# Performance work log

Hardware: AMD Instinct MI355X
Metric: run time of the kernel (lower is better)

## Reference

```python
import math
import jax
import jax.numpy as jnp
from jax import lax
import numpy as np

D_MODEL = 1024
BATCH = 8
SEQ = 2048
DEPTH = 4

CTX_LEN = 256
GRID_W = 64
D_A = 512
H_A = 8
HD_A = D_A // H_A
H_B = 4
DK_B = 128
DV_B = 128
D_B = H_B * DV_B
H_C = 4
DK_C = 128
DV_C = 128
D_C = H_C * DV_C
D_MIX = D_A + D_B + D_C
CONV_W = 4
CONV_PAD = 2
CHUNK_B = 64
CHUNK_C = 16
RG_C = 8.0
EPS = 1e-6
SPLIT_SIZES = (D_A, D_A, 2 * H_B * DK_B + D_B, 2 * H_B, 2 * H_B, D_B,
               H_C * DK_C, 2 * H_C * DK_C, H_C * DV_C, D_C)
N_IN = sum(SPLIT_SIZES)


def rms_norm(x, w):
    xf = x.astype(jnp.float32)
    y = xf * lax.rsqrt(jnp.mean(xf * xf, axis=-1, keepdims=True) + EPS)
    return (y * w.astype(jnp.float32)).astype(x.dtype)


def l2norm(x):
    xf = x.astype(jnp.float32)
    return xf * lax.rsqrt(jnp.sum(xf * xf, axis=-1, keepdims=True) + EPS)


def _rev(a):
    return jnp.flip(a, axis=1)


def dw_conv(x, w):
    return lax.conv_general_dilated(
        x, w[:, None, :].astype(x.dtype), window_strides=(1,),
        padding=[(CONV_PAD, CONV_W - 1 - CONV_PAD)],
        dimension_numbers=('NWC', 'WIO', 'NWC'), feature_group_count=x.shape[-1])


def _to_chunks(x, chunk):
    bsz, t_len = x.shape[:2]
    x = x.reshape((bsz, t_len // chunk, chunk) + x.shape[2:])
    return jnp.moveaxis(x, 3, 2)


def _from_chunks(x):
    x = jnp.moveaxis(x, 2, 3)
    return x.reshape((x.shape[0], x.shape[1] * x.shape[2]) + x.shape[3:])


def to_col_major(u, rows):
    bsz, t_len, d = u.shape
    return u.reshape(bsz, rows, GRID_W, d).transpose(0, 2, 1, 3).reshape(bsz, t_len, d)


def from_col_major(u, rows):
    bsz, t_len, d = u.shape
    return u.reshape(bsz, GRID_W, rows, d).transpose(0, 2, 1, 3).reshape(bsz, t_len, d)


def rglru(x, w_r, b_r, w_i, b_i, lam, h0):
    bsz, t_len, _ = x.shape
    xf = x.astype(jnp.float32)
    xh = xf.reshape(bsz, t_len, H_A, HD_A)
    r = jax.nn.sigmoid(jnp.einsum('bthi,hij->bthj', xh, w_r.astype(jnp.float32)).reshape(bsz, t_len, D_A) + b_r)
    i = jax.nn.sigmoid(jnp.einsum('bthi,hij->bthj', xh, w_i.astype(jnp.float32)).reshape(bsz, t_len, D_A) + b_i)
    log_a = -RG_C * r * jax.nn.softplus(-lam.astype(jnp.float32))
    a = jnp.exp(log_a)
    u = jnp.sqrt(-jnp.expm1(2.0 * log_a)) * (i * xf)

    def combine(lhs, rhs):
        a1, u1 = lhs
        a2, u2 = rhs
        return a1 * a2, a2 * u1 + u2

    a_cum, h = lax.associative_scan(combine, (a, u), axis=1)
    h = h + a_cum * h0[:, None, :]
    return h, h[:, -1]


def gated_delta_chunked(q, k, v, g, beta, s0):
    f32 = jnp.float32
    q = _to_chunks(q.astype(f32) * DK_B ** -0.5, CHUNK_B)
    k = _to_chunks(k.astype(f32), CHUNK_B)
    v = _to_chunks(v.astype(f32), CHUNK_B)
    g = jnp.cumsum(_to_chunks(g.astype(f32), CHUNK_B), axis=-1)
    beta = _to_chunks(beta.astype(f32), CHUNK_B)
    idx = jnp.arange(CHUNK_B)
    causal = idx[:, None] >= idx[None, :]
    strict = idx[:, None] > idx[None, :]
    decay = jnp.exp(jnp.where(causal, g[..., :, None] - g[..., None, :], -jnp.inf))
    kb = k * beta[..., None]
    a_int = jnp.where(strict, jnp.einsum('bnhcd,bnhsd->bnhcs', kb, k) * decay, 0.0)
    eye = jnp.eye(CHUNK_B, dtype=f32)
    t_inv = lax.linalg.triangular_solve(eye + a_int, jnp.broadcast_to(eye, a_int.shape),
                                        left_side=True, lower=True, unit_diagonal=True)
    u = jnp.einsum('bnhcs,bnhse->bnhce', t_inv, v * beta[..., None])
    w = jnp.einsum('bnhcs,bnhsd->bnhcd', t_inv, kb * jnp.exp(g)[..., None])
    qk = jnp.einsum('bnhcd,bnhsd->bnhcs', q, k) * decay
    q_dec = q * jnp.exp(g)[..., None]
    g_last = g[..., -1]
    k_dec = k * jnp.exp(g_last[..., None] - g)[..., None]

    def step(s, inp):
        qk_n, u_n, w_n, q_n, k_n, gl_n = inp
        v_new = u_n - jnp.einsum('bhcd,bhde->bhce', w_n, s)
        o = jnp.einsum('bhcd,bhde->bhce', q_n, s) + jnp.einsum('bhcs,bhse->bhce', qk_n, v_new)
        s = s * jnp.exp(gl_n)[..., None, None] + jnp.einsum('bhcd,bhce->bhde', k_n, v_new)
        return s, o

    xs = tuple(jnp.moveaxis(t, 1, 0) for t in (qk, u, w, q_dec, k_dec, g_last))
    s_fin, o = lax.scan(step, s0, xs)
    return _from_chunks(jnp.moveaxis(o, 0, 1)), s_fin


def gla_chunked(q, k, v, log_f, s0):
    f32 = jnp.float32
    q = _to_chunks(q.astype(f32), CHUNK_C)
    k = _to_chunks(k.astype(f32), CHUNK_C)
    v = _to_chunks(v.astype(f32), CHUNK_C)
    b = jnp.cumsum(_to_chunks(log_f.astype(f32), CHUNK_C), axis=-2)
    idx = jnp.arange(CHUNK_C)
    causal = idx[:, None] >= idx[None, :]
    dec = jnp.exp(jnp.where(causal[:, :, None], b[..., :, None, :] - b[..., None, :, :], -jnp.inf))
    scores = jnp.einsum('bnhcd,bnhsd,bnhcsd->bnhcs', q, k, dec)
    o_intra = jnp.einsum('bnhcs,bnhse->bnhce', scores, v)
    b_last = b[..., -1, :]
    q_dec = q * jnp.exp(b)
    k_dec = k * jnp.exp(b_last[..., None, :] - b)
    upd = jnp.einsum('bnhcd,bnhce->bnhde', k_dec, v)

    def step(s, inp):
        dec_n, upd_n = inp
        return s * dec_n[..., None] + upd_n, s

    s_fin, s_start = lax.scan(step, s0, (jnp.moveaxis(jnp.exp(b_last), 1, 0), jnp.moveaxis(upd, 1, 0)))
    o_inter = jnp.einsum('bnhcd,nbhde->bnhce', q_dec, s_start)
    return _from_chunks(o_intra + o_inter), s_fin


def mixer_core(u, w_in_l, conv_a_w_l, conv_a_b_l, rg_w_r_l, rg_b_r_l, rg_w_i_l, rg_b_i_l, rg_lam_l,
               conv_b_w_l, a_log_l, dt_bias_l, lb_l, init):
    bsz, t_len, _ = u.shape
    f32 = jnp.float32
    z = jnp.einsum('btd,dn->btn', u, w_in_l)
    xa, ga, qkv, a_lg, b_lg, gb, qc, fc, ic, gc = jnp.split(z, np.cumsum(SPLIT_SIZES)[:-1].tolist(), axis=-1)
    a_f0, a_b0, b_f0, b_b0, c_f0, c_b0 = init
    xa = dw_conv(xa, conv_a_w_l) + conv_a_b_l
    ha_f, a_f1 = rglru(xa, rg_w_r_l[0], rg_b_r_l[0], rg_w_i_l[0], rg_b_i_l[0], rg_lam_l[0], a_f0)
    ha_b, a_b1 = rglru(_rev(xa), rg_w_r_l[1], rg_b_r_l[1], rg_w_i_l[1], rg_b_i_l[1], rg_lam_l[1], a_b0)
    ya = ha_f + _rev(ha_b)
    qkv = jax.nn.silu(dw_conv(qkv, conv_b_w_l))
    qb, kb, vb = jnp.split(qkv, [H_B * DK_B, 2 * H_B * DK_B], axis=-1)
    qb = l2norm(qb.reshape(bsz, t_len, H_B, DK_B))
    kb = l2norm(kb.reshape(bsz, t_len, H_B, DK_B))
    vb = vb.reshape(bsz, t_len, H_B, DV_B)
    g = -jnp.exp(a_log_l) * jax.nn.softplus(a_lg.reshape(bsz, t_len, 2, H_B).astype(f32) + dt_bias_l)
    beta = jax.nn.sigmoid(b_lg.reshape(bsz, t_len, 2, H_B).astype(f32))
    ob_f, b_f1 = gated_delta_chunked(qb, kb, vb, g[:, :, 0], beta[:, :, 0], b_f0)
    ob_b, b_b1 = gated_delta_chunked(_rev(qb), _rev(kb), _rev(vb), _rev(g[:, :, 1]), _rev(beta[:, :, 1]), b_b0)
    ob = ob_f + _rev(ob_b)
    qc = jax.nn.silu(qc).reshape(bsz, t_len, H_C, DK_C)
    ic = ic.reshape(bsz, t_len, H_C, DV_C)
    fg = lb_l + (1.0 - lb_l) * jax.nn.sigmoid(fc.reshape(bsz, t_len, 2, H_C * DK_C).astype(f32))
    kc = (1.0 - fg).reshape(bsz, t_len, 2, H_C, DK_C)
    log_f = jnp.log(fg).reshape(bsz, t_len, 2, H_C, DK_C)
    oc_f, c_f1 = gla_chunked(qc, kc[:, :, 0], ic, log_f[:, :, 0], c_f0)
    oc_b, c_b1 = gla_chunked(_rev(qc), _rev(kc[:, :, 1]), _rev(ic), _rev(log_f[:, :, 1]), c_b0)
    oc = oc_f + _rev(oc_b)
    dt = u.dtype
    core = (ya.astype(dt), ga, ob.astype(dt), gb, oc.astype(dt), gc)
    states = (a_f1, a_b1, b_f1, b_b1, c_f1, c_b1)
    return core, states


def merge(core, gdn_norm_l, hg_norm_l):
    ya, ga, ob, gb, oc, gc = core
    bsz, t_len = ya.shape[:2]
    yb = rms_norm(ob, gdn_norm_l).reshape(bsz, t_len, D_B)
    yc = rms_norm(oc, hg_norm_l).reshape(bsz, t_len, D_C)
    return jnp.concatenate([ya * jax.nn.silu(ga), yb * jax.nn.silu(gb), yc * jax.nn.silu(gc)], axis=-1)


def setup_inputs(seed: int = 0) -> dict:
    key = jax.random.key(seed)
    ks = jax.random.split(key, 24)
    f32 = jnp.float32

    def nrm(k, shape, s):
        return jax.random.normal(k, shape, f32) * s

    a8 = jax.random.uniform(ks[11], (DEPTH, 2, D_A), f32, 0.9, 0.999)
    sig = a8 ** (1.0 / RG_C)
    rg_lam = jnp.log(sig) - jnp.log1p(-sig)
    a_log = jnp.log(jax.random.uniform(ks[13], (DEPTH, 2, H_B), f32, 1.0, 16.0))
    dt = jnp.exp(jax.random.uniform(ks[14], (DEPTH, 2, H_B), f32, math.log(1e-3), math.log(1e-1)))
    dt_bias = dt + jnp.log(-jnp.expm1(-dt))
    return {
        'x': nrm(ks[0], (BATCH, SEQ, D_MODEL), 1.0),
        'c': nrm(ks[1], (BATCH, D_MODEL), 1.0),
        'ctx': nrm(ks[2], (BATCH, CTX_LEN, D_MODEL), 1.0),
        'c_ctx': nrm(ks[3], (D_MODEL,), 1.0),
        'w_ada': nrm(ks[4], (DEPTH, D_MODEL, 3 * D_MODEL), 0.5 * D_MODEL ** -0.5),
        'b_ada': nrm(ks[5], (DEPTH, 3 * D_MODEL), 0.02),
        'norm_pre': 1.0 + nrm(ks[6], (DEPTH, D_MODEL), 0.02),
        'norm_post': 1.0 + nrm(ks[7], (DEPTH, D_MODEL), 0.02),
        'w_in': nrm(ks[8], (DEPTH, D_MODEL, N_IN), D_MODEL ** -0.5),
        'conv_a_w': nrm(ks[9], (DEPTH, CONV_W, D_A), CONV_W ** -0.5),
        'conv_a_b': nrm(ks[10], (DEPTH, D_A), 0.02),
        'rg_w_r': nrm(ks[12], (DEPTH, 2, H_A, HD_A, HD_A), HD_A ** -0.5),
        'rg_b_r': nrm(ks[15], (DEPTH, 2, D_A), 0.1),
        'rg_w_i': nrm(ks[16], (DEPTH, 2, H_A, HD_A, HD_A), HD_A ** -0.5),
        'rg_b_i': nrm(ks[17], (DEPTH, 2, D_A), 0.1),
        'rg_lam': rg_lam,
        'conv_b_w': nrm(ks[18], (DEPTH, CONV_W, 2 * H_B * DK_B + D_B), CONV_W ** -0.5),
        'gdn_a_log': a_log,
        'gdn_dt_bias': dt_bias,
        'gdn_norm': 1.0 + nrm(ks[19], (DEPTH, DV_B), 0.02),
        'hg_lb': nrm(ks[20], (DEPTH, 2, H_C * DK_C), 0.1),
        'hg_norm': 1.0 + nrm(ks[21], (DEPTH, DV_C), 0.02),
        'w_out': nrm(ks[22], (DEPTH, D_MIX, D_MODEL), D_MIX ** -0.5),
    }


def reference(x, c, ctx, c_ctx, w_ada, b_ada, norm_pre, norm_post, w_in, conv_a_w, conv_a_b,
              rg_w_r, rg_b_r, rg_w_i, rg_b_i, rg_lam, conv_b_w, gdn_a_log, gdn_dt_bias, gdn_norm,
              hg_lb, hg_norm, w_out):
    f32 = jnp.float32
    bsz, t_len, _ = x.shape
    rows = t_len // GRID_W
    lb_w = jax.nn.softmax(hg_lb.astype(f32), axis=0)
# ... rest of the reference not shown
```

## Files before the change

### kernel.hip

```cpp
#include <hip/hip_runtime.h>
#include <hip/hip_cooperative_groups.h>
#include <cstdio>
namespace cg = cooperative_groups;

typedef __attribute__((ext_vector_type(8))) short bf16x8;
typedef __attribute__((ext_vector_type(4))) float f32x4;
typedef unsigned short u16;
#define DEV __device__ __forceinline__

constexpr int DM = 1024, TL = 2048, TCX = 256, TS = 2304, GB = 4, GR = GB * TS, NG = 2;
constexpr int NZ = 5760, DEPTH = 4;
constexpr int C_XA = 0, C_Q = 512, C_K = 1024, C_V = 1536, C_QC = 2048, C_F0 = 2560, C_IC = 3584,
              C_GA = 4096, C_GB = 4608, C_GC = 5120, C_AB = 5632;
constexpr int NCH = GR / 64;
constexpr float EPS = 1e-6f;
constexpr int WPB = 2;

constexpr size_t al256(size_t x) { return (x + 255) & ~(size_t)255; }
constexpr size_t O_WTIN = 0;
constexpr size_t O_WTOUT = O_WTIN + al256((size_t)DEPTH * NZ * 1024 * 2);
constexpr size_t O_WGT = O_WTOUT + al256((size_t)DEPTH * 1024 * 1536 * 2);
constexpr size_t O_MOD = O_WGT + al256((size_t)DEPTH * 2 * 2 * 8 * 4096 * 2);
constexpr size_t O_LBS = O_MOD + al256((size_t)DEPTH * 9 * 3072 * 4);
constexpr size_t O_HC = O_LBS + al256((size_t)DEPTH * 1024 * 4);
constexpr size_t O_Z = O_HC + al256((size_t)GB * TCX * 1024 * 4);
constexpr size_t O_ZT = O_Z + al256((size_t)GR * NZ * 2);
constexpr size_t O_AB = O_ZT + al256((size_t)512 * GR * 2);
constexpr size_t O_BSH = O_AB + al256((size_t)GR * 16 * 4);
constexpr size_t BSH_ONE = (size_t)GR * 512 * 2;
constexpr size_t O_BIT = O_BSH + al256(4 * BSH_ONE);
constexpr size_t BIT_SZ = 17408;
constexpr size_t O_CREC = O_BIT + al256((size_t)NCH * 4 * 2 * BIT_SZ);
constexpr size_t CREC_SZ = 33280;
constexpr size_t O_OB = O_CREC + al256((size_t)NCH * 4 * 2 * CREC_SZ);
constexpr size_t O_OC = O_OB + al256((size_t)2 * GR * 512 * 2);
constexpr size_t O_AP = O_OC + al256((size_t)2 * GR * 512 * 2);
constexpr size_t O_AH = O_AP + al256((size_t)NCH * 2 * 512 * 4);
constexpr size_t O_ACAR = O_AH + al256((size_t)NCH * 2 * 512 * 4);
constexpr size_t O_ALA = O_ACAR + al256((size_t)NCH * 2 * 512 * 4);
constexpr size_t O_AU = O_ALA + al256((size_t)2 * GR * 512 * 2);
constexpr size_t O_BAR = O_AU + al256((size_t)2 * GR * 512 * 2);
constexpr size_t WS_TOTAL = O_BAR + al256(3456 * 4);

constexpr int LDS_BYTES = 73728;
#ifndef REP_A
#define REP_A 1
#endif
#ifndef REP_G
#define REP_G 1
#endif
#ifndef REP_M
#define REP_M 1
#endif

struct P {
  const float *x, *c, *ctx, *c_ctx, *w_ada, *b_ada, *norm_pre, *norm_post, *w_in, *conv_a_w, *conv_a_b, *rg_w_r,
      *rg_b_r, *rg_w_i, *rg_b_i, *rg_lam, *conv_b_w, *gdn_a_log, *gdn_dt_bias, *gdn_norm, *hg_lb, *hg_norm, *w_out;
  float* out;
  char* ws;
};

DEV int opq(int x) { asm volatile("" : "+v"(x)); return x; }
DEV int opqs(int x) { asm volatile("" : "+s"(x)); return x; }
typedef __attribute__((ext_vector_type(2))) __bf16 bf16x2_t;
typedef __attribute__((ext_vector_type(2))) float f32x2_t;
DEV u16 f2bf(float f) { __bf16 r = (__bf16)f; return __builtin_bit_cast(u16, r); }
DEV float bf2f(u16 h) { return __uint_as_float(((unsigned)h) << 16); }
DEV unsigned pk2(float a, float b) { f32x2_t v = {a, b}; bf16x2_t r = __builtin_convertvector(v, bf16x2_t); return __builtin_bit_cast(unsigned, r); }
DEV float sigm(float x) { return __builtin_amdgcn_rcpf(1.f + __expf(-x)); }
DEV float silu(float x) { return x * __builtin_amdgcn_rcpf(1.f + __expf(-x)); }
DEV float softplus(float x) { return x > 20.f ? x : log1pf(__expf(x)); }
DEV f32x4 mfma(bf16x8 a, bf16x8 b, f32x4 c) { return __builtin_amdgcn_mfma_f32_16x16x32_bf16(a, b, c, 0, 0, 0); }
DEV bf16x8 ld8(const u16* p) { return *reinterpret_cast<const bf16x8*>(p); }
DEV int lat_map(int l, int t) { return (l & 1) ? ((t & 63) * 32 + (t >> 6)) : t; }
DEV int orig_col(int n) {
  if (n < 512) return n;
  if (n < 2048) return n + 512;
  if (n < 4096) return n + 1040;
  if (n < 4608) return n - 4096 + 512;
  if (n < 5120) return n - 4608 + 2576;
  if (n < 5632) return n + 16;
  if (n < 5648) return n - 5632 + 2560;
  return -1;
}
DEV float zval(const u16* z, int rb, int cp, int n, int col) {
  if (cp < 0 && (n == 0 || n == 4)) return 0.f;
  if (cp > 63 && (n == 3 || n == 35)) return 0.f;
  return bf2f(z[(size_t)(rb + cp) * NZ + col]);
}

DEV void ph0_ada(const P& p, int item, char* smem) {
  float* sc = (float*)smem;
  float* red = (float*)(smem + 36864);
  const int tid = threadIdx.x, lane = tid & 63, wv = tid >> 6;
  for (int i = tid; i < 9 * 1024; i += 256) {
    int v = i >> 10, d = i & 1023;
    float cv = (v < 8) ? p.c[v * 1024 + d] : p.c_ctx[d];
    sc[i] = silu(cv);
  }
  __syncthreads();
  const int col = item * 64 + lane;
  const int l = col / 3072, e = col % 3072;
  const float* w = p.w_ada + (size_t)l * 1024 * 3072 + e + (size_t)(256 * wv) * 3072;
  const float* scw = sc + 256 * wv;
  float acc[9];
#pragma unroll
  for (int i = 0; i < 9; ++i) acc[i] = 0.f;
  for (int d = 0; d < 256; d += 16) {
    float wr[16];
#pragma unroll
    for (int k = 0; k < 16; ++k) wr[k] = w[(size_t)(d + k) * 3072];
#pragma unroll
    for (int k = 0; k < 16; ++k)
#pragma unroll
      for (int i = 0; i < 9; ++i) acc[i] += scw[i * 1024 + d + k] * wr[k];
  }
#pragma unroll
  for (int i = 0; i < 9; ++i) red[(wv * 9 + i) * 64 + lane] = acc[i];
  __syncthreads();
  float* mod = (float*)(p.ws + O_MOD);
  for (int idx = tid; idx < 9 * 64; idx += 256) {
    int i = idx >> 6, ln = idx & 63;
    float sum = red[(0 * 9 + i) * 64 + ln] + red[(1 * 9 + i) * 64 + ln] + red[(2 * 9 + i) * 64 + ln] + red[(3 * 9 + i) * 64 + ln];
    int cc = item * 64 + ln, l2 = cc / 3072, e2 = cc % 3072;
    mod[((size_t)l2 * 9 + i) * 3072 + e2] = sum + p.b_ada[l2 * 3072 + e2];
  }
  __syncthreads();
}
DEV void tconv_tile(const float* src, int lds_, u16* dst, int ldd, int k0, int n0, bool mapcol, char* smem) {
  float* t = (float*)smem;
  const int tid = threadIdx.x, nn = tid & 63, kq = tid >> 6;
  const int n = n0 + nn;
  const int sn0 = mapcol ? orig_col(n) : n;
  const float msk = (sn0 >= 0) ? 1.f : 0.f;
  const int sn = sn0 >= 0 ? sn0 : 0;
  float v[16];
#pragma unroll
  for (int k = 0; k < 16; ++k) v[k] = src[(size_t)(k0 + kq + 4 * k) * lds_ + sn];
#pragma unroll
  for (int k = 0; k < 16; ++k) t[(kq + 4 * k) * 65 + nn] = v[k] * msk;
  __syncthreads();
  {
    const int kk = tid & 63, nq = tid >> 6;
#pragma unroll
    for (int k = 0; k < 16; ++k) {
      int n2 = nq + 4 * k;
      dst[(size_t)(n0 + n2) * ldd + k0 + kk] = f2bf(t[kk * 65 + n2]);
    }
  }
  __syncthreads();
}
DEV void phase0(const P& p, char* smem) {
  const int n_ada = 192, n_in = DEPTH * 16 * 90, n_out = DEPTH * 24 * 16, n_g = 128, n_lb = 4;
  const int total = n_ada + n_in + n_out + n_g + n_lb;
  for (int it = blockIdx.x; it < total; it += gridDim.x) {
    int i = it;
    if (i < n_ada) { ph0_ada(p, i, smem); continue; }
    i -= n_ada;
    if (i < n_in) {
      int l = i / 1440, r = i % 1440, kt = r / 90, nt = r % 90;
      tconv_tile(p.w_in + (size_t)l * 1024 * 5648, 5648, (u16*)(p.ws + O_WTIN) + (size_t)l * NZ * 1024, 1024, kt * 64,
                 nt * 64, true, smem);
      continue;
    }
    i -= n_in;
    if (i < n_out) {
      int l = i / 384, r = i % 384, kt = r / 16, nt = r % 16;
      tconv_tile(p.w_out + (size_t)l * 1536 * 1024, 1024, (u16*)(p.ws + O_WTOUT) + (size_t)l * 1024 * 1536, 1536,
                 kt * 64, nt * 64, false, smem);
      continue;
    }
    i -= n_out;
    if (i < n_g) {
      int h = i & 7, gate = (i >> 3) & 1, dir = (i >> 4) & 1, l = i >> 5;
      const float* src = (gate ? p.rg_w_i : p.rg_w_r) + ((size_t)(l * 2 + dir) * 8 + h) * 4096;
      tconv_tile(src, 64, (u16*)(p.ws + O_WGT) + (size_t)i * 4096, 64, 0, 0, false, smem);
      continue;
    }
    i -= n_g;
    {
      int j = i * 256 + threadIdx.x;
      float v[4], mx = -1e30f;
      for (int l = 0; l < 4; ++l) { v[l] = p.hg_lb[l * 1024 + j]; mx = fmaxf(mx, v[l]); }
      float s = 0.f;
      for (int l = 0; l < 4; ++l) { v[l] = __expf(v[l] - mx); s += v[l]; }
      float* lbs = (float*)(p.ws + O_LBS);
      float cum = 0.f;
      for (int l = 0; l < 4; ++l) {
        if (l > 0) cum += v[l] / s;
        lbs[l * 1024 + j] = cum;
      }
    }
  }
}

// ... 290 lines not shown
        }
      } else {
#pragma unroll
        for (int k = 15; k >= 0; --k) {
          int c = 16 * seg + k;
          st = av[c * 64 + sj] * st + uv[c * 64 + sj];
          yacc[k] += st;
        }
      }
    }
    __syncthreads();
  }
  if (mode == 1) {
#pragma unroll
    for (int k = 0; k < 16; ++k) {
      size_t zi = (size_t)(rb + 16 * seg + k) * NZ + C_GA + sch;
      float gate = bf2f(z[zi]);
      z[zi] = f2bf(yacc[k] * silu(gate));
    }
  }
}

DEV void a_fin(const P& p, int l, int item, char* smem) {
  float* segP = (float*)smem;
  float* segH = segP + 512;
  const int tid = opq(threadIdx.x), seg = tid >> 6, sj = tid & 63;
  const int cgk = item >> 3, hA = item & 7, rb = cgk * 64, sch = hA * 64 + sj;
  u16* z = (u16*)(p.ws + O_Z);
  const u16* ALA = (const u16*)(p.ws + O_ALA);
  const u16* AU = (const u16*)(p.ws + O_AU);
  u16 lab[2][16], ub[2][16], gt[16];
#pragma unroll
  for (int dir = 0; dir < 2; ++dir)
#pragma unroll
    for (int k = 0; k < 16; ++k) {
      size_t gi = ((size_t)dir * GR + rb + 16 * seg + k) * 512 + sch;
      lab[dir][k] = ALA[gi];
      ub[dir][k] = AU[gi];
    }
#pragma unroll
  for (int k = 0; k < 16; ++k) gt[k] = z[(size_t)(rb + 16 * seg + k) * NZ + C_GA + sch];
  float car0 = ((const float*)(p.ws + O_ACAR))[((size_t)cgk * 2 + 0) * 512 + sch];
  float car1 = ((const float*)(p.ws + O_ACAR))[((size_t)cgk * 2 + 1) * 512 + sch];
  float af[2][16];
#pragma unroll
  for (int dir = 0; dir < 2; ++dir) {
    float ls = 0.f, H = 0.f;
#pragma unroll
    for (int kk = 0; kk < 16; ++kk) {
      const int k = dir ? 15 - kk : kk;
      float la_ = bf2f(lab[dir][k]);
      float a = __expf(la_);
      af[dir][k] = a;
      H = a * H + bf2f(ub[dir][k]);
      ls += la_;
    }
    segP[(dir * 4 + seg) * 64 + sj] = __expf(ls);
    segH[(dir * 4 + seg) * 64 + sj] = H;
  }
  __syncthreads();
  float yacc[16];
#pragma unroll
  for (int k = 0; k < 16; ++k) yacc[k] = 0.f;
#pragma unroll
  for (int dir = 0; dir < 2; ++dir) {
    float st = dir ? car1 : car0;
    const int nbefore = dir ? 3 - seg : seg;
    for (int q = 0; q < nbefore; ++q) {
      int sg = dir ? 3 - q : q;
      st = segP[(dir * 4 + sg) * 64 + sj] * st + segH[(dir * 4 + sg) * 64 + sj];
    }
#pragma unroll
    for (int kk = 0; kk < 16; ++kk) {
      const int k = dir ? 15 - kk : kk;
      st = af[dir][k] * st + bf2f(ub[dir][k]);
      yacc[k] += st;
    }
  }
#pragma unroll
  for (int k = 0; k < 16; ++k)
    z[(size_t)(rb + 16 * seg + k) * NZ + C_GA + sch] = f2bf(yacc[k] * silu(bf2f(gt[k])));
  __syncthreads();
}

DEV void a_fin2(const P& p, int l, int item, char* smem) {
  float* segP = (float*)smem;
  float* segH = segP + 1024;
  const int tid = opq(threadIdx.x), sg = tid >> 5, cp = tid & 31;
  const int cgk = item >> 3, hA = item & 7, rb = cgk * 64, sch = hA * 64 + 2 * cp;
  u16* z = (u16*)(p.ws + O_Z);
  const u16* ALA = (const u16*)(p.ws + O_ALA);
  const u16* AU = (const u16*)(p.ws + O_AU);
  unsigned lab[2][8], ub[2][8], gt[8];
#pragma unroll
  for (int dir = 0; dir < 2; ++dir)
#pragma unroll
    for (int k = 0; k < 8; ++k) {
      size_t gi = ((size_t)dir * GR + rb + 8 * sg + k) * 512 + sch;
      lab[dir][k] = *(const unsigned*)(ALA + gi);
      ub[dir][k] = *(const unsigned*)(AU + gi);
    }
#pragma unroll
  for (int k = 0; k < 8; ++k) gt[k] = *(const unsigned*)(z + (size_t)(rb + 8 * sg + k) * NZ + C_GA + sch);
  const float2 car0 = *(const float2*)((const float*)(p.ws + O_ACAR) + ((size_t)cgk * 2 + 0) * 512 + sch);
  const float2 car1 = *(const float2*)((const float*)(p.ws + O_ACAR) + ((size_t)cgk * 2 + 1) * 512 + sch);
  float af[2][8][2];
#pragma unroll
  for (int dir = 0; dir < 2; ++dir) {
    float ls0 = 0.f, ls1 = 0.f, H0 = 0.f, H1 = 0.f;
#pragma unroll
    for (int kk = 0; kk < 8; ++kk) {
      const int k = dir ? 7 - kk : kk;
      float l0 = bf2f((u16)(lab[dir][k] & 0xffff)), l1 = bf2f((u16)(lab[dir][k] >> 16));
      float a0 = __expf(l0), a1 = __expf(l1);
      af[dir][k][0] = a0; af[dir][k][1] = a1;
      H0 = a0 * H0 + bf2f((u16)(ub[dir][k] & 0xffff));
      H1 = a1 * H1 + bf2f((u16)(ub[dir][k] >> 16));
      ls0 += l0; ls1 += l1;
    }
    *(float2*)(segP + (dir * 8 + sg) * 64 + 2 * cp) = make_float2(__expf(ls0), __expf(ls1));
    *(float2*)(segH + (dir * 8 + sg) * 64 + 2 * cp) = make_float2(H0, H1);
  }
  __syncthreads();
  float y0[8], y1[8];
#pragma unroll
  for (int k = 0; k < 8; ++k) { y0[k] = 0.f; y1[k] = 0.f; }
#pragma unroll
  for (int dir = 0; dir < 2; ++dir) {
    float s0 = dir ? car1.x : car0.x, s1 = dir ? car1.y : car0.y;
    const int nbefore = dir ? 7 - sg : sg;
    for (int q = 0; q < nbefore; ++q) {
      int sq = dir ? 7 - q : q;
      float2 pp = *(const float2*)(segP + (dir * 8 + sq) * 64 + 2 * cp);
      float2 hh = *(const float2*)(segH + (dir * 8 + sq) * 64 + 2 * cp);
      s0 = pp.x * s0 + hh.x;
      s1 = pp.y * s1 + hh.y;
    }
#pragma unroll
    for (int kk = 0; kk < 8; ++kk) {
      const int k = dir ? 7 - kk : kk;
      s0 = af[dir][k][0] * s0 + bf2f((u16)(ub[dir][k] & 0xffff));
      s1 = af[dir][k][1] * s1 + bf2f((u16)(ub[dir][k] >> 16));
      y0[k] += s0; y1[k] += s1;
    }
  }
#pragma unroll
  for (int k = 0; k < 8; ++k) {
    float g0 = bf2f((u16)(gt[k] & 0xffff)), g1 = bf2f((u16)(gt[k] >> 16));
    *(unsigned*)(z + (size_t)(rb + 8 * sg + k) * NZ + C_GA + sch) = pk2(y0[k] * silu(g0), y1[k] * silu(g1));
  }
  __syncthreads();
}

DEV void a_carry(const P& p, int item) {
  int t = item * 256 + threadIdx.x;
  int ch = t & 511, dir = (t >> 9) & 1, lb = t >> 10;
  const float* AP = (const float*)(p.ws + O_AP);
  const float* AH = (const float*)(p.ws + O_AH);
  float* AC = (float*)(p.ws + O_ACAR);
  float st = 0.f;
  float pv[36], hv[36];
#pragma unroll
  for (int j = 0; j < 36; ++j) {
    int n = dir ? (j < 4 ? 3 - j : 39 - j) : j;
    size_t idx = ((size_t)(lb * 36 + n) * 2 + dir) * 512 + ch;
    pv[j] = AP[idx];
    hv[j] = AH[idx];
  }
#pragma unroll
  for (int j = 0; j < 36; ++j) {
    int n = dir ? (j < 4 ? 3 - j : 39 - j) : j;
    size_t idx = ((size_t)(lb * 36 + n) * 2 + dir) * 512 + ch;
    AC[idx] = st;
    st = pv[j] * st + hv[j];
  }
}

DEV void b_local(const P& p, int l, int item, char* smem) {
  u16* qs = (u16*)smem;
  u16* ks = qs + 64 * 136;
  float* Am = (float*)(smem + 34816);
  float* gc = (float*)(smem + 34816 + 32768);
  float* bt = gc + 128;
  const int tid = opq(threadIdx.x), lane = tid & 63, w = tid >> 6, fr = lane & 15, fq = lane >> 4;
  const int cgk = item >> 2, h = item & 3, n = cgk % 36, rb = cgk * 64;
  const u16* z = (const u16*)(p.ws + O_Z);
  u16* qn = (u16*)(p.ws + O_BSH);
  u16* kn = qn + (size_t)GR * 512;
  u16* vb = kn + (size_t)GR * 512;
  u16* knT = vb + (size_t)GR * 512;
  const float* ab = (const float*)(p.ws + O_AB);
  {
    u16* Tt = (u16*)Am;
    uint4 st[5];
#define BL_TLOAD(which)                                                                                  \
  _Pragma("unroll") for (int k = 0; k < 5; ++k) {                                                        \
    int idx = tid + 256 * k, row = idx >> 4, seg = idx & 15, cp = row - 2;                               \
    bool ok = (idx < 1072) && !((cp < 0 && (n == 0 || n == 4)) || (cp > 63 && (n == 3 || n == 35)));    \
    st[k] = make_uint4(0u, 0u, 0u, 0u);                                                                  \
    if (ok) st[k] = *(const uint4*)(z + (size_t)(rb + cp) * NZ + C_Q + (which)*512 + h * 128 + seg * 8); \
  }
    BL_TLOAD(0)
#pragma unroll
    for (int which = 0; which < 3; ++which) {
#pragma unroll
      for (int k = 0; k < 5; ++k) {
        int idx = tid + 256 * k, row = idx >> 4, seg = idx & 15;
        if (idx < 1072) *(uint4*)(Tt + row * 136 + seg * 8) = st[k];
      }
      __syncthreads();
      if (which < 2) { BL_TLOAD(which + 1) }
      float cw[2][4];
#pragma unroll
      for (int hh = 0; hh < 2; ++hh)
#pragma unroll
        for (int tap = 0; tap < 4; ++tap)
          cw[hh][tap] = p.conv_b_w[(size_t)(l * 4 + tap) * 1536 + which * 512 + h * 128 + lane + 64 * hh];
#pragma unroll 4
      for (int c = w; c < 64; c += 4) {
        float v[2];
#pragma unroll
        for (int hh = 0; hh < 2; ++hh) {
          int d = lane + 64 * hh;
          float a = 0.f;
#pragma unroll
          for (int tap = 0; tap < 4; ++tap) a += cw[hh][tap] * bf2f(Tt[(c + tap) * 136 + d]);
          v[hh] = silu(a);
        }
        float rs = 1.f;
        if (which < 2) {
          float sq = v[0] * v[0] + v[1] * v[1];
#pragma unroll
          for (int off = 32; off; off >>= 1) sq += __shfl_xor(sq, off);
          rs = rsqrtf(sq + EPS) * (which == 0 ? 0.08838834764831845f : 1.f);
        }
#pragma unroll
        for (int hh = 0; hh < 2; ++hh) {
          int d = lane + 64 * hh;
          u16 ob = f2bf(v[hh] * rs);
          size_t gi = (size_t)(rb + c) * 512 + h * 128 + d;
          if (which == 0) { qs[c * 136 + d] = ob; qn[gi] = ob; }
          else if (which == 1) { ks[c * 136 + d] = ob; kn[gi] = ob; }
          else vb[gi] = ob;
        }
      }
      __syncthreads();
    }
  }
  if (w < 2) {
    int dir = w, i = lane, c = dir ? 63 - i : i;
    float al = ab[(size_t)(rb + c) * 16 + dir * 4 + h], bl = ab[(size_t)(rb + c) * 16 + 8 + dir * 4 + h];
    float g = -__expf(p.gdn_a_log[(l * 2 + dir) * 4 + h]) * softplus(al + p.gdn_dt_bias[(l * 2 + dir) * 4 + h]);
#pragma unroll
    for (int off = 1; off < 64; off <<= 1) {
      float v = __shfl_up(g, off);
      if (lane >= off) g += v;
    }
    gc[dir * 64 + i] = g;
    bt[dir * 64 + i] = sigm(bl);
  }
  __syncthreads();
  for (int idx = tid; idx < 1024; idx += 256) {
    int d = idx >> 3, c8 = idx & 7;
    uint4 pk;
    pk.x = (unsigned)ks[(c8 * 8 + 0) * 136 + d] | ((unsigned)ks[(c8 * 8 + 1) * 136 + d] << 16);
    pk.y = (unsigned)ks[(c8 * 8 + 2) * 136 + d] | ((unsigned)ks[(c8 * 8 + 3) * 136 + d] << 16);
    pk.z = (unsigned)ks[(c8 * 8 + 4) * 136 + d] | ((unsigned)ks[(c8 * 8 + 5) * 136 + d] << 16);
    pk.w = (unsigned)ks[(c8 * 8 + 6) * 136 + d] | ((unsigned)ks[(c8 * 8 + 7) * 136 + d] << 16);
    *(uint4*)(knT + ((size_t)(cgk * 4 + h) * 128 + d) * 64 + c8 * 8) = pk;
  }
  for (int dir = 0; dir < 2; ++dir) {
    char* rec = p.ws + O_BIT + ((size_t)(cgk * 4 + h) * 2 + dir) * BIT_SZ;
    u16* QKm = (u16*)rec + 4096;
    float* scal = (float*)(rec + 16384);
    int irow = 16 * w + fr, ci = dir ? 63 - irow : irow;
    bf16x8 ak[4], aq[4];
#pragma unroll
    for (int s = 0; s < 4; ++s) { ak[s] = ld8(ks + ci * 136 + 32 * s + 8 * fq); aq[s] = ld8(qs + ci * 136 + 32 * s + 8 * fq); }
#pragma unroll
    for (int nt = 0; nt < 4; ++nt) {
      int jcol = 16 * nt + fr, cj = dir ? 63 - jcol : jcol;
      f32x4 kk = {0.f, 0.f, 0.f, 0.f}, qk = {0.f, 0.f, 0.f, 0.f};
#pragma unroll
      for (int s = 0; s < 4; ++s) {
        bf16x8 b = ld8(ks + cj * 136 + 32 * s + 8 * fq);
        kk = mfma(ak[s], b, kk);
        qk = mfma(aq[s], b, qk);
      }
      float gj = gc[dir * 64 + jcol];
#pragma unroll
      for (int r = 0; r < 4; ++r) {
        int i = 16 * w + 4 * fq + r;
        float dec = (jcol <= i) ? __expf(gc[dir * 64 + i] - gj) : 0.f;
        Am[(dir * 64 + i) * 64 + jcol] = (jcol < i) ? bt[dir * 64 + i] * kk[r] * dec : 0.f;
        QKm[i * 64 + jcol] = f2bf(qk[r] * dec);
      }
    }
    if (tid < 64) {
      float gl = gc[dir * 64 + 63], gi = gc[dir * 64 + tid];
      scal[tid] = __expf(gi);
      scal[64 + tid] = bt[dir * 64 + tid];
      scal[128 + tid] = __expf(gl - gi);
      if (tid == 0) scal[192] = __expf(gl);
    }
  }
  __syncthreads();
  if (w < 2) {
    int dir = w, col = lane;
    u16* Tinv = (u16*)(p.ws + O_BIT + ((size_t)(cgk * 4 + h) * 2 + dir) * BIT_SZ);
    const float* Ad = Am + dir * 4096;
    float T[64];
#pragma unroll
    for (int i = 0; i < 64; ++i) {
      float s = (i == col) ? 1.f : 0.f;
#pragma unroll
      for (int j = 0; j < i; ++j) s -= Ad[i * 64 + j] * T[j];
      T[i] = s;
      Tinv[i * 64 + col] = f2bf(s);
      __builtin_amdgcn_sched_barrier(0);
    }
  }
  __syncthreads();
}

DEV void b_seq(const P& p, int bitem, char* smem) {
  const int tid = opq(threadIdx.x), lane = tid & 63, w = tid >> 6, fr = lane & 15, fq = lane >> 4;
  const bool active = w < WPB;
// ... 779 lines not shown
#pragma unroll
        for (unsigned j = 0; j < 16; ++j) { const unsigned c = xb_ld(&bar[XB_XCNT(j)]); sum += c; cnt += (c > 0u) ? 1u : 0u; mine = (j == x) ? c : mine; }
        if (sum == G) break;
        __builtin_amdgcn_s_sleep(1);
        if ((++sp & 255u) == 0u) { if (xb_ld(&bar[XB_TMO])) break; if (sp > XB_SPIN_CAP) { atomicAdd(&bar[XB_TMO], 1u); break; } }
    }
    nloc = mine > 0u ? mine : 1u; nx = cnt > 0u ? cnt : 1u;
}

__device__ __forceinline__ void xcd_barrier(const XcdBarrier& b) {
    asm volatile("s_waitcnt vmcnt(0)" ::: "memory");
    __syncthreads();
    if (threadIdx.x == 0) {
        unsigned* bar = b.bar;
        __builtin_amdgcn_s_waitcnt(0);
        unsigned nloc = b.st[0], nx = b.st[1];
        if (nloc == 0u) { xcd_barrier_complete(bar, b.x, nloc, nx); b.st[0] = nloc; b.st[1] = nx; }
        const unsigned old = xb_add(&bar[XB_XSUB(b.x)], 1u);
        const unsigned gen = old / nloc;
        if (old + 1u == (gen + 1u) * nloc) {
            __builtin_amdgcn_fence(__ATOMIC_RELEASE, "agent");
            asm volatile("s_waitcnt vmcnt(0)" ::: "memory");
            const unsigned og = xb_add(&bar[XB_TOP], 1u);
            const unsigned tg = og / nx;
            if (og + 1u == (tg + 1u) * nx) xb_add(&bar[XB_TOPGEN], 1u);
            else XB_SPIN(xb_ld(&bar[XB_TOPGEN]) == tg, bar);
            __builtin_amdgcn_fence(__ATOMIC_ACQUIRE, "agent");
            xb_add(&bar[XB_XGEN(b.x)], 1u);
            asm volatile("s_waitcnt vmcnt(0)" ::: "memory");
        } else {
            XB_SPIN(xb_ld(&bar[XB_XGEN(b.x)]) == gen, bar);
            __builtin_amdgcn_fence(__ATOMIC_ACQUIRE, "agent");
            asm volatile("s_waitcnt vmcnt(0)" ::: "memory");
        }
    }
    __syncthreads();
}


#ifdef NO_G0
#define XG0(x)
#else
#define XG0(x) x
#endif
#ifdef NO_G1
#define XG1(x)
#else
#define XG1(x) x
#endif
#ifdef NO_BC
#define XBC(x)
#else
#define XBC(x) x
#endif
#ifdef NO_AC
#define XAC(x)
#else
#define XAC(x) x
#endif
#ifdef NO_P0
#define XP0(x)
#else
#define XP0(x) x
#endif
#ifdef NO_R
#define XR(x)
#else
#define XR(x) x
#endif
#ifdef NO_BL
#define XBL(x)
#else
#define XBL(x) x
#endif
#ifdef NO_CL
#define XCL(x)
#else
#define XCL(x) x
#endif
#ifdef NO_A0
#define XA0(x)
#else
#define XA0(x) x
#endif
#ifdef NO_A1
#define XA1(x)
#else
#define XA1(x) x
#endif
#ifdef NO_BS
#define XBS(x)
#else
#define XBS(x) x
#endif
#ifdef NO_CS
#define XCS(x)
#else
#define XCS(x) x
#endif
__global__ void __launch_bounds__(256, 2) fwd_mega(P p) {
  extern __shared__ __attribute__((aligned(16))) char smem[];
  cg::grid_group grid = cg::this_grid();
  const int G = gridDim.x;
  __shared__ uint4 xb_words;
  if (threadIdx.x == 0) xb_words = make_uint4(0u, 0u, 0u, 0u);
  __syncthreads();
  XcdBarrier xb = xcd_barrier_post((unsigned*)(p.ws + O_BAR), (volatile LAS unsigned*)&xb_words);
  XP0(phase0(p, smem));
  if (p.ws == nullptr) grid.sync();
  xcd_barrier(xb);
  u16* z = (u16*)(p.ws + O_Z);
  u16* zT = (u16*)(p.ws + O_ZT);
  float* ab = (float*)(p.ws + O_AB);
  float* o = (float*)(p.ws + O_BSH);
  const u16* u = (const u16*)(p.ws + O_BIT);
  for (int g = 0; g < NG; ++g) {
    XR(phaseR(p, g, 0));
    xcd_barrier(xb);
    for (int l = 0; l < DEPTH; ++l) {
      for (int rep = 0; rep < REP_G; ++rep) {
        const u16* Bt = (const u16*)(p.ws + O_WTIN) + (size_t)l * NZ * 1024;
        if ((G & 7) == 0) {
          const int x = blockIdx.x & 7, bl = blockIdx.x >> 3, nbl = G >> 3;
          for (int q = bl; q < 9 * 45; q += nbl) { XG0(gemm_tile<0>(u, 1024, Bt, 1024, 9 * x + q % 9, q / 9, z, zT, ab, o, smem)); }
        } else {
          for (int t = blockIdx.x; t < 72 * 45; t += G) { XG0(gemm_tile<0>(u, 1024, Bt, 1024, t % 72, t / 72, z, zT, ab, o, smem)); }
        }
      }
      xcd_barrier(xb);
      for (int rep2 = 0; rep2 < REP_M; ++rep2) {
      for (int rep3 = 0; rep3 < REP_A; ++rep3) {
        if (rep3) xcd_barrier(xb);
        const int nb = NCH * 4, nc = NCH * 4, na = NCH * 8;
        if (G == 512) {
          const int bx = blockIdx.x;
          XCL(c_local2(p, l, bx, smem));
          if (bx < 64) { XCL(c_local2(p, l, 512 + bx, smem)); }
          XBL(b_local(p, l, bx, smem));
          if (bx >= 64 && bx < 128) { XBL(b_local(p, l, 448 + bx, smem)); }
          if (bx < 128) { XA0(a_item(p, l, bx, 0, smem)); }
          else {
            for (int t = 128 + (bx - 128); t < na; t += 384) { XA0(a_item(p, l, t, 0, smem)); }
          }
        } else {
          for (int t = blockIdx.x; t < nb + nc + na; t += G) {
            if (t < nc) { XCL(c_local2(p, l, t, smem)); }
            else if (t < nb + nc) { XBL(b_local(p, l, t - nc, smem)); }
            else { XA0(a_item(p, l, t - nb - nc, 0, smem)); }
          }
        }
      }
      xcd_barrier(xb);
      {
        for (int t = blockIdx.x; t < 256 + 16; t += G) {
          if (t < 128) { XBS(b_seq2(p, t, smem)); }
          else if (t < 256) { XCS(c_seq2(p, t - 128, smem)); }
          else { XAC(a_carry(p, t - 256)); }
        }
      }
      xcd_barrier(xb);
      }
      {
        const int na = NCH * 8, nm = GR / 8;
        for (int t = blockIdx.x; t < na + nm; t += G) {
          if (t < na) { XA1(a_fin2(p, l, t, smem)); }
          else { XBC(bc_merge(p, l, t - na)); }
        }
      }
      xcd_barrier(xb);
      for (int rep = 0; rep < REP_G; ++rep) {
        const u16* Bt = (const u16*)(p.ws + O_WTOUT) + (size_t)l * 1024 * 1536;
        if (l == DEPTH - 1) {
          for (int t = blockIdx.x; t < 64 * 8; t += G) {
            const int q = t % 64, rt = (q >> 4) * 18 + 2 + (q & 15);
            XG1(gemm_tile<1>(z + C_GA, NZ, Bt, 1536, rt, t / 64, z, zT, ab, o, smem));
          }
        } else {
          for (int t = blockIdx.x; t < 72 * 8; t += G) { XG1(gemm_tile<1>(z + C_GA, NZ, Bt, 1536, t % 72, t / 72, z, zT, ab, o, smem)); }
        }
      }
      xcd_barrier(xb);
      XR(phaseR(p, g, l + 1));
      if (l + 1 < DEPTH) xcd_barrier(xb);
    }
  }
}

extern "C" void kernel_launch(void* const* d_in, const int* in_sizes, int n_in, void* d_out, int out_size, void* d_ws,
                              size_t ws_size, hipStream_t stream) {
  static int grid_blocks = 0;
  if (!grid_blocks) {
    int dev = 0, cus = 0, per_cu = 0;
    hipGetDevice(&dev);
    hipDeviceGetAttribute(&cus, hipDeviceAttributeMultiprocessorCount, dev);
    hipFuncSetAttribute((const void*)fwd_mega, hipFuncAttributeMaxDynamicSharedMemorySize, LDS_BYTES);
    hipOccupancyMaxActiveBlocksPerMultiprocessor(&per_cu, fwd_mega, 256, LDS_BYTES);
    if (per_cu > 2) per_cu = 2;
    if (per_cu < 1) per_cu = 1;
    grid_blocks = cus * per_cu;
  }
  if (ws_size < WS_TOTAL) {
    fprintf(stderr, "workspace too small: %zu < %zu\n", ws_size, (size_t)WS_TOTAL);
    return;
  }
  P p{};
  const float** f = (const float**)&p;
  for (int i = 0; i < 23; ++i) f[i] = (const float*)d_in[i];
  p.out = (float*)d_out;
  p.ws = (char*)d_ws;
  hipMemsetAsync((char*)d_ws + O_BAR, 0, XCD_BAR_WORDS * 4, stream);
  void* args[] = {&p};
  hipError_t e = hipLaunchCooperativeKernel((void*)fwd_mega, dim3(grid_blocks), dim3(256), args, LDS_BYTES, stream);
  if (e != hipSuccess) fprintf(stderr, "cooperative launch failed: %s (grid %d)\n", hipGetErrorString(e), grid_blocks);
}
```

Baseline: 4.330 ms.

## Overlap RG-LRU finalization with sequential scans using a carry-ready flag

```diff
diff --git a/kernel.hip b/kernel.hip
--- a/kernel.hip
+++ b/kernel.hip
@@ -40,7 +40,7 @@
 constexpr size_t O_ALA = O_ACAR + al256((size_t)NCH * 2 * 512 * 4);
 constexpr size_t O_AU = O_ALA + al256((size_t)2 * GR * 512 * 2);
 constexpr size_t O_BAR = O_AU + al256((size_t)2 * GR * 512 * 2);
-constexpr size_t WS_TOTAL = O_BAR + al256(3456 * 4);
+constexpr size_t WS_TOTAL = O_BAR + al256(3456 * 4 + 256);
 
 constexpr int LDS_BYTES = 73728;
 #ifndef REP_A
@@ -637,7 +637,7 @@
   __syncthreads();
 }
 
-DEV void a_carry(const P& p, int item) {
+DEV void a_carry(const P& p, int item, unsigned* flag) {
   int t = item * 256 + threadIdx.x;
   int ch = t & 511, dir = (t >> 9) & 1, lb = t >> 10;
   const float* AP = (const float*)(p.ws + O_AP);
@@ -658,6 +658,13 @@
     size_t idx = ((size_t)(lb * 36 + n) * 2 + dir) * 512 + ch;
     AC[idx] = st;
     st = pv[j] * st + hv[j];
+  }
+  asm volatile("s_waitcnt vmcnt(0)" ::: "memory");
+  __syncthreads();
+  if (threadIdx.x == 0) {
+    __builtin_amdgcn_fence(__ATOMIC_RELEASE, "agent");
+    asm volatile("s_waitcnt vmcnt(0)" ::: "memory");
+    __hip_atomic_fetch_add(flag, 1u, __ATOMIC_RELAXED, __HIP_MEMORY_SCOPE_AGENT);
   }
 }
 
@@ -1743,20 +1750,37 @@
       }
       xcd_barrier(xb);
       {
-        for (int t = blockIdx.x; t < 256 + 16; t += G) {
-          if (t < 128) { XBS(b_seq2(p, t, smem)); }
-          else if (t < 256) { XCS(c_seq2(p, t - 128, smem)); }
-          else { XAC(a_carry(p, t - 256)); }
-        }
-      }
-      xcd_barrier(xb);
+        unsigned* cflag = (unsigned*)(p.ws + O_BAR) + XCD_BAR_WORDS + (g * DEPTH + l);
+        const int na = NCH * 8;
+        for (int part = 0; part < 2; ++part) {
+          int a0 = na, astep = 1;
+          if (part == 0) {
+            for (int t = blockIdx.x; t < 256 + 16; t += G) {
+              if (t < 128) { XBS(b_seq2(p, t, smem)); }
+              else if (t < 256) { XCS(c_seq2(p, t - 128, smem)); }
+              else { XAC(a_carry(p, t - 256, cflag)); }
+            }
+            if (G == 512 && blockIdx.x >= 384) {
+              if (threadIdx.x == 0) {
+                unsigned sp = 0;
+                while (__hip_atomic_load(cflag, __ATOMIC_RELAXED, __HIP_MEMORY_SCOPE_AGENT) < 16u && ++sp < (1u << 24)) __builtin_amdgcn_s_sleep(2);
+                __builtin_amdgcn_fence(__ATOMIC_ACQUIRE, "agent");
+                asm volatile("s_waitcnt vmcnt(0)" ::: "memory");
+              }
+              __syncthreads();
+              a0 = blockIdx.x - 384; astep = 128;
+            }
+          } else if (G != 512) {
+            a0 = blockIdx.x; astep = G;
+          }
+          for (int t = a0; t < na; t += astep) { XA1(a_fin2(p, l, t, smem)); }
+          if (part == 0) xcd_barrier(xb);
+        }
+      }
       }
       {
-        const int na = NCH * 8, nm = GR / 8;
-        for (int t = blockIdx.x; t < na + nm; t += G) {
-          if (t < na) { XA1(a_fin2(p, l, t, smem)); }
-          else { XBC(bc_merge(p, l, t - na)); }
-        }
+        const int nm = GR / 8;
+        for (int t = blockIdx.x; t < nm; t += G) { XBC(bc_merge(p, l, t)); }
       }
       xcd_barrier(xb);
       for (int rep = 0; rep < REP_G; ++rep) {
@@ -1799,7 +1823,7 @@
   for (int i = 0; i < 23; ++i) f[i] = (const float*)d_in[i];
   p.out = (float*)d_out;
   p.ws = (char*)d_ws;
-  hipMemsetAsync((char*)d_ws + O_BAR, 0, XCD_BAR_WORDS * 4, stream);
+  hipMemsetAsync((char*)d_ws + O_BAR, 0, XCD_BAR_WORDS * 4 + 256, stream);
   void* args[] = {&p};
   hipError_t e = hipLaunchCooperativeKernel((void*)fwd_mega, dim3(grid_blocks), dim3(256), args, LDS_BYTES, stream);
   if (e != hipSuccess) fprintf(stderr, "cooperative launch failed: %s (grid %d)\n", hipGetErrorString(e), grid_blocks);
```

After: 4.330 ms. No clear change (-0.0%).
